# Performance work log

Measured on AMD Instinct MI355X. Metric: run time of the kernel, lower is better.

The kernel has to match this reference:

```python
import jax, jax.numpy as jnp
from jax import lax

D_MODEL = 1024
BATCH = 8
SEQ = 2048
DEPTH = 2
DEC_BATCH = 128
DEC_SEQ = 1
PAST_LEN = 16384

N_MIXERS = 4
D_MIX = D_MODEL
D_GROUP = D_MIX // N_MIXERS
D_IN_PROJ = 8 * D_GROUP
GMLP_HEADS = 4
GMLP_HEAD_DIM = D_GROUP // GMLP_HEADS
CHUNK = 128
CONF_WIDTH = 31
SC_WIDTH = 3
POOL_WINDOWS = (2, 4, 8, 16)
POOL_GROUPS = len(POOL_WINDOWS)
POOL_GROUP_DIM = D_GROUP // POOL_GROUPS
POOL_BUF = max(POOL_WINDOWS) - 1
MEM_LEN = 256
XATTN_HEADS = 4
XATTN_HEAD_DIM = D_MODEL // XATTN_HEADS
D_FF = 4 * D_MODEL
EPS = 1e-6


def rms_norm(x, g):
    xf = x.astype(jnp.float32)
    y = xf * lax.rsqrt(jnp.mean(xf * xf, axis=-1, keepdims=True) + EPS)
    return (y * g.astype(jnp.float32)).astype(x.dtype)


def layer_norm(x, g, b):
    xf = x.astype(jnp.float32)
    xc = xf - jnp.mean(xf, axis=-1, keepdims=True)
    y = xc * lax.rsqrt(jnp.mean(xc * xc, axis=-1, keepdims=True) + EPS)
    return (y * g.astype(jnp.float32) + b.astype(jnp.float32)).astype(x.dtype)


def causal_depthwise_conv(buf, x, w):
    xx = jnp.concatenate([buf.astype(x.dtype), x], axis=1)
    out = lax.conv_general_dilated(xx, w[:, None, :].astype(x.dtype), window_strides=(1,), padding='VALID',
                                   dimension_numbers=('NWC', 'WIO', 'NWC'), feature_group_count=x.shape[-1])
    return out, xx[:, -(w.shape[0] - 1):]


def chunk_spatial_gate(v, ws, bs):
    bsz, t, c = v.shape
    n_chunks = -(-t // CHUNK)
    vp = jnp.pad(v, ((0, 0), (0, n_chunks * CHUNK - t), (0, 0)))
    vp = vp.reshape(bsz, n_chunks, CHUNK, GMLP_HEADS, GMLP_HEAD_DIM)
    mask = jnp.tril(jnp.ones((CHUNK, CHUNK), dtype=bool))
    wsm = jnp.where(mask[None], ws, jnp.zeros_like(ws)).astype(v.dtype)
    z = jnp.einsum('hts,bcshd->bcthd', wsm, vp) + bs.T.astype(v.dtype)[None, None, :, :, None]
    return z.reshape(bsz, n_chunks * CHUNK, c)[:, :t]


def multiscale_pool(buf, x, pos0, w_pool, scale):
    bsz, t, c = x.shape
    xx = jnp.concatenate([buf.astype(x.dtype), x], axis=1)
    cs = jnp.cumsum(xx.astype(jnp.float32), axis=1)
    cs = jnp.concatenate([jnp.zeros((bsz, 1, c), jnp.float32), cs], axis=1)
    ends = cs[:, POOL_BUF + 1:POOL_BUF + 1 + t]
    pos = pos0 + jnp.arange(t, dtype=jnp.int32)
    outs = []
    for g, w in enumerate(POOL_WINDOWS):
        lo, hi = g * POOL_GROUP_DIM, (g + 1) * POOL_GROUP_DIM
        starts = cs[:, POOL_BUF + 1 - w:POOL_BUF + 1 - w + t, lo:hi]
        cnt = jnp.minimum(w, pos + 1).astype(jnp.float32)[None, :, None]
        outs.append((ends[..., lo:hi] - starts) / cnt)
    pooled = (jnp.concatenate(outs, axis=-1) - x.astype(jnp.float32)).astype(x.dtype)
    pooled = pooled.reshape(bsz, t, POOL_GROUPS, POOL_GROUP_DIM)
    y = jnp.einsum('btgc,gcd->btgd', pooled, w_pool).reshape(bsz, t, c) * scale
    return y, xx[:, -POOL_BUF:]


def token_mixers(h, buf_glu, buf_short, buf_pool, pos0, w_in, gmlp_ln_g, gmlp_ln_b, gmlp_ws, gmlp_bs,
                 conf_dw, conf_dw_b, conf_ln_g, conf_ln_b, sc_dw, pool_w, pool_scale, mix_out_g, w_out):
    bsz, t, _ = h.shape
    z = h @ w_in
    u, v, glu_a, glu_g, sc_b, sc_c, sc_x, pool_x = jnp.split(z, 8, axis=-1)
    vn = layer_norm(v, gmlp_ln_g, gmlp_ln_b)
    y_a = u * chunk_spatial_gate(vn, gmlp_ws, gmlp_bs)
    glu = glu_a * jax.nn.sigmoid(glu_g)
    conv_b, new_glu = causal_depthwise_conv(buf_glu, glu, conf_dw)
    y_b = jax.nn.silu(layer_norm(conv_b + conf_dw_b, conf_ln_g, conf_ln_b))
    conv_c, new_short = causal_depthwise_conv(buf_short, sc_c * sc_x, sc_dw)
    y_c = sc_b * conv_c
    y_d, new_pool = multiscale_pool(buf_pool, pool_x, pos0, pool_w, pool_scale)
    y = jnp.stack([y_a, y_b, y_c, y_d], axis=2)
    y = rms_norm(y, mix_out_g.reshape(N_MIXERS, D_GROUP)).reshape(bsz, t, D_MIX)
    return y @ w_out, vn, new_glu, new_short, new_pool


def mem_kv(mem, g_mem, w_k, w_v):
    bsz = mem.shape[0]
    m = rms_norm(mem, g_mem)
    k = (m @ w_k).reshape(bsz, MEM_LEN, XATTN_HEADS, XATTN_HEAD_DIM)
    v = (m @ w_v).reshape(bsz, MEM_LEN, XATTN_HEADS, XATTN_HEAD_DIM)
    return k, v


def cross_attend(h, k, v, w_q, w_o):
    bsz, t, _ = h.shape
    q = (h @ w_q).reshape(bsz, t, XATTN_HEADS, XATTN_HEAD_DIM)
    s = jnp.einsum('bthd,bmhd->bhtm', q, k.astype(h.dtype)).astype(jnp.float32) * (XATTN_HEAD_DIM ** -0.5)
    p = jax.nn.softmax(s, axis=-1).astype(h.dtype)
    o = jnp.einsum('bhtm,bmhd->bthd', p, v.astype(h.dtype)).reshape(bsz, t, XATTN_HEADS * XATTN_HEAD_DIM)
    return o @ w_o


def sq_relu_mlp(h, w1, w2):
    a = jax.nn.relu(h @ w1)
    return (a * a) @ w2


def nrm(k, shape, scale):
    return jax.random.normal(k, shape, jnp.float32) * scale


def gain(k, shape):
    return 1.0 + 0.02 * jax.random.normal(k, shape, jnp.float32)


def setup_inputs(seed: int = 0) -> dict:
    key = jax.random.key(seed)
    ks = jax.random.split(key, 33)
    hd = XATTN_HEADS * XATTN_HEAD_DIM
    return {
        'x_prompt': nrm(ks[0], (BATCH, SEQ, D_MODEL), 1.0),
        'x_sample': nrm(ks[1], (DEC_BATCH, DEC_SEQ, D_MODEL), 1.0),
        'mem_prompt': nrm(ks[2], (BATCH, MEM_LEN, D_MODEL), 1.0),
        'cache_mem_k': nrm(ks[3], (DEPTH, DEC_BATCH, MEM_LEN, XATTN_HEADS, XATTN_HEAD_DIM), 1.0),
        'cache_mem_v': nrm(ks[4], (DEPTH, DEC_BATCH, MEM_LEN, XATTN_HEADS, XATTN_HEAD_DIM), 1.0),
        'state_conv_glu': nrm(ks[5], (DEPTH, DEC_BATCH, CONF_WIDTH - 1, D_GROUP), 0.5),
        'state_conv_short': nrm(ks[6], (DEPTH, DEC_BATCH, SC_WIDTH - 1, D_GROUP), 0.5),
        'state_pool': nrm(ks[7], (DEPTH, DEC_BATCH, POOL_BUF, D_GROUP), 1.0),
        'norm_mix': gain(ks[8], (DEPTH, D_MODEL)),
        'w_in': nrm(ks[9], (DEPTH, D_MODEL, D_IN_PROJ), D_MODEL ** -0.5),
        'gmlp_ln_g': gain(ks[10], (DEPTH, D_GROUP)),
        'gmlp_ln_b': nrm(ks[11], (DEPTH, D_GROUP), 0.02),
        'gmlp_ws': nrm(ks[12], (DEPTH, GMLP_HEADS, CHUNK, CHUNK), 0.5 * CHUNK ** -0.5),
        'gmlp_bs': gain(ks[13], (DEPTH, GMLP_HEADS, CHUNK)),
        'conf_dw': nrm(ks[14], (DEPTH, CONF_WIDTH, D_GROUP), CONF_WIDTH ** -0.5),
        'conf_dw_b': nrm(ks[15], (DEPTH, D_GROUP), 0.02),
        'conf_ln_g': gain(ks[16], (DEPTH, D_GROUP)),
        'conf_ln_b': nrm(ks[17], (DEPTH, D_GROUP), 0.02),
        'sc_dw': nrm(ks[18], (DEPTH, SC_WIDTH, D_GROUP), SC_WIDTH ** -0.5),
        'pool_w': nrm(ks[19], (DEPTH, POOL_GROUPS, POOL_GROUP_DIM, POOL_GROUP_DIM), POOL_GROUP_DIM ** -0.5),
        'pool_scale': gain(ks[20], (DEPTH, D_GROUP)),
        'mix_out_g': gain(ks[21], (DEPTH, D_MIX)),
        'w_out': nrm(ks[22], (DEPTH, D_MIX, D_MODEL), D_MIX ** -0.5),
        'norm_xattn': gain(ks[23], (DEPTH, D_MODEL)),
        'norm_mem': gain(ks[24], (DEPTH, D_MODEL)),
        'w_xq': nrm(ks[25], (DEPTH, D_MODEL, hd), D_MODEL ** -0.5),
        'w_xk': nrm(ks[26], (DEPTH, D_MODEL, hd), D_MODEL ** -0.5),
        'w_xv': nrm(ks[27], (DEPTH, D_MODEL, hd), D_MODEL ** -0.5),
        'w_xo': nrm(ks[28], (DEPTH, hd, D_MODEL), hd ** -0.5),
        'norm_ffn': gain(ks[29], (DEPTH, D_MODEL)),
        'w_ff1': nrm(ks[30], (DEPTH, D_MODEL, D_FF), D_MODEL ** -0.5),
        'w_ff2': nrm(ks[31], (DEPTH, D_FF, D_MODEL), D_FF ** -0.5),
        'norm_final': gain(ks[32], (D_MODEL,)),
    }


def reference(x_prompt, x_sample, mem_prompt, cache_mem_k, cache_mem_v, state_conv_glu, state_conv_short,
              state_pool, norm_mix, w_in, gmlp_ln_g, gmlp_ln_b, gmlp_ws, gmlp_bs, conf_dw, conf_dw_b,
              conf_ln_g, conf_ln_b, sc_dw, pool_w, pool_scale, mix_out_g, w_out, norm_xattn, norm_mem,
              w_xq, w_xk, w_xv, w_xo, norm_ffn, w_ff1, w_ff2, norm_final):
    xp, xs = x_prompt, x_sample
    bp = xp.shape[0]
    mk_p, mv_p, glu_p, glu_s, sh_p, sh_s, pl_p, pl_s, v_s = [], [], [], [], [], [], [], [], []
    for l in range(DEPTH):
        mix_l = (w_in[l], gmlp_ln_g[l], gmlp_ln_b[l], gmlp_ws[l], gmlp_bs[l], conf_dw[l], conf_dw_b[l],
                 conf_ln_g[l], conf_ln_b[l], sc_dw[l], pool_w[l], pool_scale[l], mix_out_g[l], w_out[l])
        zb_glu = jnp.zeros((bp, CONF_WIDTH - 1, D_GROUP), xp.dtype)
        zb_sh = jnp.zeros((bp, SC_WIDTH - 1, D_GROUP), xp.dtype)
        zb_pl = jnp.zeros((bp, POOL_BUF, D_GROUP), xp.dtype)
        m_out, _, ng, nsh, npl = token_mixers(rms_norm(xp, norm_mix[l]), zb_glu, zb_sh, zb_pl, 0, *mix_l)
        xp = xp + m_out
        k_p, v_p = mem_kv(mem_prompt, norm_mem[l], w_xk[l], w_xv[l])
        xp = xp + cross_attend(rms_norm(xp, norm_xattn[l]), k_p, v_p, w_xq[l], w_xo[l])
        xp = xp + sq_relu_mlp(rms_norm(xp, norm_ffn[l]), w_ff1[l], w_ff2[l])
        mk_p.append(k_p); mv_p.append(v_p); glu_p.append(ng); sh_p.append(nsh); pl_p.append(npl)
        m_out, vn_s, ng, nsh, npl = token_mixers(rms_norm(xs, norm_mix[l]), state_conv_glu[l],
                                                 state_conv_short[l], state_pool[l], PAST_LEN, *mix_l)
        xs = xs + m_out
        xs = xs + cross_attend(rms_norm(xs, norm_xattn[l]), cache_mem_k[l], cache_mem_v[l], w_xq[l], w_xo[l])
        xs = xs + sq_relu_mlp(rms_norm(xs, norm_ffn[l]), w_ff1[l], w_ff2[l])
        glu_s.append(ng); sh_s.append(nsh); pl_s.append(npl); v_s.append(vn_s)
    y_prompt = rms_norm(xp, norm_final)
    y_sample = rms_norm(xs, norm_final)
    new_mem_k_prompt = jnp.stack(mk_p, axis=0)
    new_mem_v_prompt = jnp.stack(mv_p, axis=0)
    new_conv_glu_prompt = jnp.stack(glu_p, axis=0)
    new_conv_glu_sample = jnp.stack(glu_s, axis=0)
    new_conv_short_prompt = jnp.stack(sh_p, axis=0)
    new_conv_short_sample = jnp.stack(sh_s, axis=0)
    new_pool_prompt = jnp.stack(pl_p, axis=0)
    new_pool_sample = jnp.stack(pl_s, axis=0)
    new_gmlp_v_sample = jnp.stack(v_s, axis=0)
    return (y_prompt, y_sample, new_mem_k_prompt, new_mem_v_prompt, new_conv_glu_prompt, new_conv_glu_sample,
            new_conv_short_prompt, new_conv_short_sample, new_pool_prompt, new_pool_sample, new_gmlp_v_sample)
```

## Files before the change

### kernel.hip

```cpp
#define DUPMASK 0
#include <hip/hip_runtime.h>
#include <hip/hip_cooperative_groups.h>
#include <cstdio>
#include <cstdint>
namespace cg = cooperative_groups;
namespace pg8 {
#define PG8_LAS __attribute__((address_space(3)))
typedef unsigned short bf16_t;
typedef short bf16x8 __attribute__((ext_vector_type(8)));
typedef float f32x4 __attribute__((ext_vector_type(4)));
typedef unsigned u32x4 __attribute__((ext_vector_type(4)));
constexpr int BM = 256, BK = 64, HALF = 128, HTB = HALF * BK * 2  , STAGE_BYTES = 8 * HTB, NXCD = 8, WGM = 8;

__host__ __device__ __forceinline__ int lds_byte(int r, int c) { const int st = (r >> 4) * 2 + (c >> 5), rr = r & 15, cc = c & 31, ob = rr * 64 + cc * 2; return st * 1024 + (ob ^ (((ob >> 9) & 1) << 5)); }
__host__ __device__ __forceinline__ void stage_rc(int b, int& R, int& C) { const int st = b / 1024, sb = b % 1024, swz = sb ^ (((sb >> 9) & 1) << 5); R = (st >> 1) * 16 + swz / 64; C = (st & 1) * 32 + (swz % 64) / 2; }
__host__ __device__ __forceinline__ int perm32(int rho) { const int n = rho >> 4, i = rho & 15; return 8 * (i >> 2) + 4 * n + (i & 3); }

struct Unit { int pm, pn; };
struct Gemm { const bf16_t* A; const bf16_t* Bt; int M, N, K; };

struct StaticOrder {
    int nM, nN, nwg, G, c;
    __host__ __device__ void init(int M, int N, int G_, int c_) { nM = M / BM; nN = N / BM; nwg = nM * nN; G = G_; c = c_; }
    __host__ __device__ bool next(int i, Unit& u) const {
// ... 165 lines not shown
constexpr size_t O_YP = 0, O_YS = O_YP + (size_t)MP * DM, O_MK = O_YS + (size_t)NS * DM, O_MV = O_MK + (size_t)NL * MM * DM, O_GLUP = O_MV + (size_t)NL * MM * DM,
                 O_GLUS = O_GLUP + (size_t)NL * NB * 30 * DG, O_SHP = O_GLUS + (size_t)NL * NS * 30 * DG, O_SHS = O_SHP + (size_t)NL * NB * 2 * DG,
                 O_PLP = O_SHS + (size_t)NL * NS * 2 * DG, O_PLS = O_PLP + (size_t)NL * NB * 15 * DG, O_GV = O_PLS + (size_t)NL * NS * 15 * DG, O_END = O_GV + (size_t)NL * NS * DG;

enum { I_XP = 0, I_XS, I_MEM, I_CK, I_CV, I_SGLU, I_SSH, I_SPL, I_NMIX, I_WIN, I_LNG, I_LNB, I_GWS, I_GBS, I_CDW, I_CDWB, I_CLNG, I_CLNB, I_SCDW, I_PW, I_PSC, I_MOG, I_WOUT,
       I_NXA, I_NMEM, I_WQ, I_WK, I_WV, I_WO, I_NFF, I_WF1, I_WF2, I_NFIN, N_IN };

DI unsigned pk2(float lo, float hi) { f32x2_t v = {lo, hi}; bf16x2_t b = __builtin_convertvector(v, bf16x2_t); return __builtin_bit_cast(unsigned, b); }
DI float bf2f(unsigned short u) { return __uint_as_float((unsigned)u << 16); }
DI float bflo(unsigned u) { return __uint_as_float(u << 16); }
DI float bfhi(unsigned u) { return __uint_as_float(u & 0xffff0000u); }
DI f32x4 ld_bf4(const bf16_t* p) { const u32x2 w = *(const u32x2*)p; return (f32x4){bflo(w.x), bfhi(w.x), bflo(w.y), bfhi(w.y)}; }
DI void st_bf4(bf16_t* p, f32x4 v) { u32x2 w; w.x = pk2(v.x, v.y); w.y = pk2(v.z, v.w); *(u32x2*)p = w; }
DI float wave_sum(float v) {
#pragma unroll
    for (int o = 1; o < 64; o <<= 1) v += __shfl_xor(v, o);
    return v;
}
DI float hsum4(f32x4 v) { return (v.x + v.y) + (v.z + v.w); }
DI float hsq4(f32x4 v) { return (v.x * v.x + v.y * v.y) + (v.z * v.z + v.w * v.w); }
DI float sigmoidf_(float x) { return 1.0f / (1.0f + __expf(-x)); }
DI float row_rs(const float* ss16) {
    const f32x4* sp = (const f32x4*)ss16; const f32x4 a = sp[0], b = sp[1], c = sp[2], d = sp[3];
    const float s = (hsum4(a) + hsum4(b)) + (hsum4(c) + hsum4(d));
    return rsqrtf(s * (1.0f / DM) + EPS);
}

template <int MODE  > struct EpiScale {
    static constexpr bool PERM = true, AFTER_DRAIN = false;
    bf16_t* O; int ldc; const float* ss;
    DI void operator()(const f32x4 (&acc)[2][2][4][2], const pg8::Unit& u, int wr, int wc, int fr, int fq) const {
        const int row0 = u.pm * 256 + wr * 64 + fr, col0 = u.pn * 256 + wc * 32 + 8 * fq;
#pragma unroll
        for (int ai = 0; ai < 2; ++ai)
#pragma unroll
            for (int m = 0; m < 4; ++m) {
                const int row = row0 + ai * 128 + m * 16;
                float rs = row_rs(ss + (size_t)row * 16); if (MODE == 1) rs *= 0.0625f;
                bf16_t* rowp = O + (size_t)row * ldc + col0;
#pragma unroll
                for (int bj = 0; bj < 2; ++bj) {
                    f32x4 v0 = acc[ai][bj][m][0] * rs, v1 = acc[ai][bj][m][1] * rs;
                    if (MODE == 2) {
#pragma unroll
                        for (int j = 0; j < 4; ++j) { float a = fmaxf(v0[j], 0.f), b = fmaxf(v1[j], 0.f); v0[j] = a * a; v1[j] = b * b; }
                    }
                    u32x4 w; w.x = pk2(v0[0], v0[1]); w.y = pk2(v0[2], v0[3]); w.z = pk2(v1[0], v1[1]); w.w = pk2(v1[2], v1[3]);
                    *(u32x4*)(rowp + bj * 128) = w;
                }
            }
    }
};
struct EpiKV {
    static constexpr bool PERM = true, AFTER_DRAIN = false;
    const float* mss; float* outK; float* outV; bf16_t* KP; bf16_t* VT;
    DI void operator()(const f32x4 (&acc)[2][2][4][2], const pg8::Unit& u, int wr, int wc, int fr, int fq) const {
        const int l = u.pn >> 3, w8 = u.pn & 7, isV = w8 >> 2, h = w8 & 3, b = u.pm;
        const int row0 = u.pm * 256 + wr * 64 + fr, colh0 = h * 256 + wc * 32 + 8 * fq;
        float* outp = (isV ? outV : outK) + (size_t)l * MM * DM;
#pragma unroll
        for (int ai = 0; ai < 2; ++ai)
#pragma unroll
            for (int m = 0; m < 4; ++m) {
                const int row = row0 + ai * 128 + m * 16;
                const float rs = rsqrtf(mss[row] * (1.0f / DM) + EPS);
#pragma unroll
                for (int bj = 0; bj < 2; ++bj) {
                    const int colh = colh0 + bj * 128;
                    const f32x4 v0 = acc[ai][bj][m][0] * rs, v1 = acc[ai][bj][m][1] * rs;
                    *(f32x4*)(outp + (size_t)row * DM + colh) = v0; *(f32x4*)(outp + (size_t)row * DM + colh + 4) = v1;
                    if (!isV) {
                        u32x4 w; w.x = pk2(v0[0], v0[1]); w.y = pk2(v0[2], v0[3]); w.z = pk2(v1[0], v1[1]); w.w = pk2(v1[2], v1[3]);
                        *(u32x4*)(KP + ((size_t)l * MM + row) * DM + colh) = w;
                    } else {
                        bf16_t* vt = VT + ((size_t)((l * NB + b) * 4 + h) * 256 + (colh & 255)) * 256 + (row & 255);
#pragma unroll
                        for (int j = 0; j < 4; ++j) { vt[(size_t)j * 256] = (bf16_t)(pk2(v0[j], 0.f) & 0xffffu); vt[(size_t)(j + 4) * 256] = (bf16_t)(pk2(v1[j], 0.f) & 0xffffu); }
                    }
                }
            }
    }
};
struct EpiRes {
    static constexpr bool PERM = false, AFTER_DRAIN = false;
    const float* xold; float* xnew; bf16_t* xb; float* ss;
    DI void operator()(const f32x4 (&acc)[2][2][4][2], const pg8::Unit& u, int wr, int wc, int fr, int fq) const {
        const int row0 = u.pm * 256 + wr * 64 + fr, col0 = u.pn * 256 + wc * 32 + 4 * fq;
#pragma unroll
        for (int ai = 0; ai < 2; ++ai)
#pragma unroll
            for (int m = 0; m < 4; ++m) {
                const int row = row0 + ai * 128 + m * 16; const size_t off = (size_t)row * DM + col0;
                float sq = 0.f;
#pragma unroll
                for (int bj = 0; bj < 2; ++bj)
#pragma unroll
                    for (int n = 0; n < 2; ++n) {
                        const f32x4 o = *(const f32x4*)(xold + off + bj * 128 + n * 16) + acc[ai][bj][m][n];
                        *(f32x4*)(xnew + off + bj * 128 + n * 16) = o; st_bf4(xb + off + bj * 128 + n * 16, o); sq += hsq4(o);
                    }
                sq += __shfl_xor(sq, 16); sq += __shfl_xor(sq, 32);
                if (fq == 0) ss[(size_t)row * 16 + u.pn * 4 + wc] = sq;
                asm volatile("" ::: "memory");
            }
    }
};

template <int AMODE, bool SSQ> DI void sgemm_item(const float* A, int lda, const bf16_t* Bt, int ldb, int n0, int kbase, float* Out, int ldo, const float* ssq_in, float* ssq_out, int wave, int lane) {
    const int r = lane & 15, q = lane >> 4;
    const float* ap = A + (size_t)(16 * wave + r) * lda + kbase + 16 * q;
    const bf16_t* bp = Bt + (size_t)(n0 + r) * ldb + kbase + 16 * q;
    f32x4 av[4][4]; bf16x8 bv[4][2];
#pragma unroll
    for (int c = 0; c < 4; ++c) {
#pragma unroll
        for (int i = 0; i < 4; ++i) av[c][i] = *(const f32x4*)(ap + 64 * c + 4 * i);
        bv[c][0] = *(const bf16x8*)(bp + 64 * c); bv[c][1] = *(const bf16x8*)(bp + 64 * c + 8);
    }
    float rsA = 1.f; if (AMODE == 1) rsA = rsqrtf(ssq_in[16 * wave + r] * (1.0f / DM) + EPS);
    f32x4 acc = {0.f, 0.f, 0.f, 0.f}; float ssq = 0.f;
#pragma unroll
    for (int c = 0; c < 4; ++c) {
        if (AMODE == 1) {
#pragma unroll
            for (int i = 0; i < 4; ++i)
#pragma unroll
                for (int j = 0; j < 4; ++j) { const float t = fmaxf(av[c][i][j] * rsA, 0.f); av[c][i][j] = t * t; }
        }
        if (SSQ) ssq += (hsq4(av[c][0]) + hsq4(av[c][1])) + (hsq4(av[c][2]) + hsq4(av[c][3]));
        u32x4 p0, p1; p0.x = pk2(av[c][0].x, av[c][0].y); p0.y = pk2(av[c][0].z, av[c][0].w); p0.z = pk2(av[c][1].x, av[c][1].y); p0.w = pk2(av[c][1].z, av[c][1].w);
        p1.x = pk2(av[c][2].x, av[c][2].y); p1.y = pk2(av[c][2].z, av[c][2].w); p1.z = pk2(av[c][3].x, av[c][3].y); p1.w = pk2(av[c][3].z, av[c][3].w);
        acc = __builtin_amdgcn_mfma_f32_16x16x32_bf16(__builtin_bit_cast(bf16x8, p0), bv[c][0], acc, 0, 0, 0);
        acc = __builtin_amdgcn_mfma_f32_16x16x32_bf16(__builtin_bit_cast(bf16x8, p1), bv[c][1], acc, 0, 0, 0);
    }
    if (SSQ) { if (n0 == 0) { ssq += __shfl_xor(ssq, 16); ssq += __shfl_xor(ssq, 32); if (q == 0) unsafeAtomicAdd(ssq_out + 16 * wave + r, ssq); } }
#pragma unroll
    for (int j = 0; j < 4; ++j) unsafeAtomicAdd(Out + (size_t)(16 * wave + 4 * q + j) * ldo + n0 + r, acc[j]);
}
template <int AMODE, bool SSQ> DI void sgemm_phase(const float* A, int K, const bf16_t* Bt, int N, float* Out, const float* ssq_in, float* ssq_out, int bx, int G, int wave, int lane) {
    const int nsl = N / 16, nit = nsl * (K / 256);
    for (int it = bx; it < nit; it += G) { const int sl = it % nsl, kp = it / nsl; sgemm_item<AMODE, SSQ>(A, K, Bt, K, sl * 16, kp * 256, Out, N, ssq_in, ssq_out, wave, lane); }
}

DI void p0_transpose_item(const float* W, const float* g, int K, int N, bf16_t* WT, int row_off, LAS float* scr, int item, int lane) {
    const int nblk = N / 32, kb = item / nblk, nb = item % nblk, k0 = 64 * kb, n0 = 32 * nb;
#pragma unroll 8
    for (int i = 0; i < 32; ++i) { const int kk = 2 * i + (lane >> 5); const float gv = g ? g[k0 + kk] : 1.f; scr[kk * 33 + (lane & 31)] = W[(size_t)(k0 + kk) * N + n0 + (lane & 31)] * gv; }
    asm volatile("s_waitcnt lgkmcnt(0)" ::: "memory");
    const int c = lane & 7;
#pragma unroll
    for (int j = 0; j < 4; ++j) { const int n = (lane >> 3) + 8 * j; const LAS float* s = scr + (8 * c) * 33 + n;
        u32x4 o; o.x = pk2(s[0 * 33], s[1 * 33]); o.y = pk2(s[2 * 33], s[3 * 33]); o.z = pk2(s[4 * 33], s[5 * 33]); o.w = pk2(s[6 * 33], s[7 * 33]);
        *(u32x4*)(WT + (size_t)(row_off + n0 + n) * K + k0 + 8 * c) = o; }
    asm volatile("s_waitcnt lgkmcnt(0)" ::: "memory");
}
DI float row_to_bf16(const float* xrow, bf16_t* orow, int lane) {
    const f32x4* xr = (const f32x4*)xrow + lane; float s = 0.f;
#pragma unroll
    for (int j = 0; j < 4; ++j) { const f32x4 v = xr[64 * j]; s += hsq4(v); st_bf4(orow + 4 * lane + 256 * j, v); }
    return wave_sum(s);
}

struct Args { const float* in[N_IN]; float* out; unsigned char* ws; int ph_lo, ph_hi; };
typedef const __attribute__((address_space(4))) Args* AP;

DI void prologue(AP a, LAS unsigned char* lds, int wave, int lane) {
    unsigned char* ws = a->ws;
    LAS float* scr = (LAS float*)(lds + wave * 16384);
    const int gw = blockIdx.x * NWAVES + wave, NGW = gridDim.x * NWAVES;
    constexpr int IT_IN = 16 * 64, IT_SQ = 16 * 32, IT_F1 = 16 * 128, IT_F2 = 64 * 32, IT_L = IT_IN + 5 * IT_SQ + IT_F1 + IT_F2;
    for (int it = gw; it < NL * IT_L; it += NGW) {
        const int l = it / IT_L; int r = it % IT_L;
        unsigned char* wl = ws + WS_W + (size_t)l * W_LSTRIDE;
        if (r < IT_IN) { p0_transpose_item(a->in[I_WIN] + (size_t)l * DM * DIN, a->in[I_NMIX] + l * DM, DM, DIN, (bf16_t*)(wl + W_IN), 0, scr, r, lane); continue; } r -= IT_IN;
        if (r < IT_SQ) { p0_transpose_item(a->in[I_WOUT] + (size_t)l * DM * DM, nullptr, DM, DM, (bf16_t*)(wl + W_OUT), 0, scr, r, lane); continue; } r -= IT_SQ;
        if (r < IT_SQ) { p0_transpose_item(a->in[I_WQ] + (size_t)l * DM * DM, a->in[I_NXA] + l * DM, DM, DM, (bf16_t*)(wl + W_Q), 0, scr, r, lane); continue; } r -= IT_SQ;
        if (r < IT_SQ) { p0_transpose_item(a->in[I_WK] + (size_t)l * DM * DM, a->in[I_NMEM] + l * DM, DM, DM, (bf16_t*)(ws + WS_WKV), l * 2048, scr, r, lane); continue; } r -= IT_SQ;
        if (r < IT_SQ) { p0_transpose_item(a->in[I_WV] + (size_t)l * DM * DM, a->in[I_NMEM] + l * DM, DM, DM, (bf16_t*)(ws + WS_WKV), l * 2048 + 1024, scr, r, lane); continue; } r -= IT_SQ;
        if (r < IT_SQ) { p0_transpose_item(a->in[I_WO] + (size_t)l * DM * DM, nullptr, DM, DM, (bf16_t*)(wl + W_O), 0, scr, r, lane); continue; } r -= IT_SQ;
        if (r < IT_F1) { p0_transpose_item(a->in[I_WF1] + (size_t)l * DM * DFF, a->in[I_NFF] + l * DM, DM, DFF, (bf16_t*)(wl + W_F1), 0, scr, r, lane); continue; } r -= IT_F1;
        p0_transpose_item(a->in[I_WF2] + (size_t)l * DFF * DM, nullptr, DFF, DM, (bf16_t*)(wl + W_F2), 0, scr, r, lane);
    }
    {
        bf16_t* XB = (bf16_t*)(ws + WS_XB); float* SS = (float*)(ws + WS_SS);
        for (int m = gw; m < MP; m += NGW) { const float s = row_to_bf16(a->in[I_XP] + (size_t)m * DM, XB + (size_t)m * DM, lane); if (lane < 16) SS[(size_t)m * 16 + lane] = lane == 0 ? s : 0.f; }
        bf16_t* MB = (bf16_t*)(ws + WS_MEMB); float* MS = (float*)(ws + WS_MEMSS);
        for (int m = gw; m < MM; m += NGW) { const float s = row_to_bf16(a->in[I_MEM] + (size_t)m * DM, MB + (size_t)m * DM, lane); if (lane == 0) MS[m] = s; }
    }
    {
        const int gt = blockIdx.x * NTHR + wave * 64 + lane, NGT = gridDim.x * NTHR;
        for (int i = gt; i < NL * 4 * 128 * 128; i += NGT) { const int l = i >> 16, r = i & 65535, t = (r >> 7) & 127, s = r & 127;
            ((bf16_t*)(ws + WS_W + (size_t)l * W_LSTRIDE + W_GWS))[r] = (bf16_t)(pk2(s <= t ? a->in[I_GWS][i] : 0.f, 0.f) & 0xffffu); }
        for (int i = gt; i < NL * 4 * 64 * 64; i += NGT) { const int l = i >> 14, r = i & 16383, g = r >> 12, d = (r >> 6) & 63, c = r & 63;
            ((bf16_t*)(ws + WS_W + (size_t)l * W_LSTRIDE + W_PWT))[r] = (bf16_t)(pk2(a->in[I_PW][(size_t)l * 16384 + g * 4096 + c * 64 + d], 0.f) & 0xffffu); }
        for (int i = gt; i < NS * DM / 4; i += NGT) ((f32x4*)(ws + WS_XS))[i] = ((const f32x4*)a->in[I_XS])[i];
        for (int i = gt; i < (int)((WS_END - WS_ZS) / 16); i += NGT) ((f32x4*)(ws + WS_ZS))[i] = (f32x4){0.f, 0.f, 0.f, 0.f};
        for (int i = gt; i < NL * 3 * NS; i += NGT) ((float*)(ws + WS_SSQ))[i] = 0.f;
    }
}

#ifndef MIXP
#define MIXP 15
#endif
constexpr int VNT_P = 136;
constexpr int TT_OFF = 69632, TT_P = 260;
constexpr int CW_OFF = 96256;
constexpr int PL_P = 264;

DI void tt_rows_out(LAS unsigned char* lds, bf16_t* Yrow0, const float* mog, int wave, int lane) {
    const LAS float* TT = (const LAS float*)(lds + TT_OFF);
    const f32x4 g = *(const f32x4*)(mog + 4 * lane);
#pragma unroll
    for (int i = 0; i < 8; ++i) {
        const int tt = 8 * wave + i;
        const f32x4 v = *(const LAS f32x4*)(TT + tt * TT_P + 4 * lane);
        const float r = rsqrtf(wave_sum(hsq4(v)) * (1.0f / DG) + EPS);
        st_bf4(Yrow0 + (size_t)tt * DM + 4 * lane, v * r * g);
    }
}

DI void mixer_unit(AP a, int l, int uidx, LAS unsigned char* lds, int wave, int lane) {
    unsigned char* ws = a->ws;
    const int b = uidx >> 5, ju = uidx & 31, t0 = ju * 64, off = t0 & 127, tc = t0 - off;
    const size_t R0 = (size_t)b * SEQ + t0;
// ... 353 lines not shown
#define XB_TOPGEN   3392
#define XCD_BAR_WORDS 3456
#define XB_SPIN_CAP (1u << 18)
DI unsigned xb_ld(unsigned* p)              { return __hip_atomic_load(p, __ATOMIC_RELAXED, __HIP_MEMORY_SCOPE_AGENT); }
DI unsigned xb_add(unsigned* p, unsigned v) { return __hip_atomic_fetch_add(p, v, __ATOMIC_RELAXED, __HIP_MEMORY_SCOPE_AGENT); }
DI unsigned xb_xcc_id() { return (unsigned)__builtin_amdgcn_s_getreg((3 << 11) | 20) & 0xFu; }
#define XB_SPIN(cond, bar) do { unsigned _sp = 0; while (cond) { __builtin_amdgcn_s_sleep(1); \
    if ((++_sp & 255u) == 0u) { if (xb_ld(&(bar)[XB_TMO])) break; if (_sp > XB_SPIN_CAP) { atomicAdd(&(bar)[XB_TMO], 1u); break; } } } } while (0)
struct XcdBarrier { unsigned* bar; unsigned x; volatile LAS unsigned* st; };
DI XcdBarrier xcd_barrier_post(unsigned* bar, volatile LAS unsigned* st) {
    XcdBarrier b; b.bar = bar; b.x = xb_xcc_id(); b.st = st;
    if (threadIdx.x == 0) (void)xb_add(&bar[XB_XCNT(b.x)], 1u);
    return b;
}
DI void xcd_barrier_complete(unsigned* bar, unsigned x, unsigned& nloc, unsigned& nx) {
    const unsigned G = gridDim.x * gridDim.y * gridDim.z;
    unsigned sum, cnt, mine, sp = 0u;
    for (;;) {
        sum = 0u; cnt = 0u; mine = 0u;
#pragma unroll
        for (unsigned j = 0; j < 16; ++j) { const unsigned c = xb_ld(&bar[XB_XCNT(j)]); sum += c; cnt += (c > 0u) ? 1u : 0u; mine = (j == x) ? c : mine; }
        if (sum == G) break;
        __builtin_amdgcn_s_sleep(1);
        if ((++sp & 255u) == 0u) { if (xb_ld(&bar[XB_TMO])) break; if (sp > XB_SPIN_CAP) { atomicAdd(&bar[XB_TMO], 1u); break; } }
    }
    nloc = mine > 0u ? mine : 1u; nx = cnt > 0u ? cnt : 1u;
}
DI void xcd_barrier(const XcdBarrier& b) {
    asm volatile("s_waitcnt vmcnt(0)" ::: "memory");
    __syncthreads();
    if (threadIdx.x == 0) {
        unsigned* bar = b.bar;
        __builtin_amdgcn_s_waitcnt(0);
        unsigned nloc = b.st[0], nx = b.st[1];
        if (nloc == 0u) { xcd_barrier_complete(bar, b.x, nloc, nx); b.st[0] = nloc; b.st[1] = nx; }
        const unsigned old = xb_add(&bar[XB_XSUB(b.x)], 1u);
        const unsigned gen = old / nloc;
        if (old + 1u == (gen + 1u) * nloc) {
            __builtin_amdgcn_fence(__ATOMIC_RELEASE, "agent");
            asm volatile("s_waitcnt vmcnt(0)" ::: "memory");
            const unsigned og = xb_add(&bar[XB_TOP], 1u);
            const unsigned tg = og / nx;
            if (og + 1u == (tg + 1u) * nx) xb_add(&bar[XB_TOPGEN], 1u);
            else XB_SPIN(xb_ld(&bar[XB_TOPGEN]) == tg, bar);
            __builtin_amdgcn_fence(__ATOMIC_ACQUIRE, "agent");
            xb_add(&bar[XB_XGEN(b.x)], 1u);
            asm volatile("s_waitcnt vmcnt(0)" ::: "memory");
        } else {
            XB_SPIN(xb_ld(&bar[XB_XGEN(b.x)]) == gen, bar);
            __builtin_amdgcn_fence(__ATOMIC_ACQUIRE, "agent");
            asm volatile("s_waitcnt vmcnt(0)" ::: "memory");
        }
    }
    __syncthreads();
}

#ifndef PMASK
#define PMASK 0xffff
#endif
#ifndef DUPMASK
#define DUPMASK 0
#endif
constexpr int N_PHASES = 18;
__global__ void __launch_bounds__(NTHR, 2) fwd_kernel(Args a_) {
    extern __shared__ __attribute__((aligned(16))) unsigned char lds_raw[];
    LAS unsigned char* lds = (LAS unsigned char*)lds_raw;
    cg::grid_group grid = cg::this_grid();
    volatile LAS unsigned* MISC = (volatile LAS unsigned*)(lds + LDS_BYTES - 256);
    if (threadIdx.x < 32) MISC[threadIdx.x] = 0u;
    __syncthreads();
    const XcdBarrier xbar = xcd_barrier_post((unsigned*)(a_.ws + WS_CTL), MISC + 8);
    const int ph_lo = a_.ph_lo, ph_hi = a_.ph_hi;
    for (int ph = ph_lo; ph < ph_hi; ++ph) {
        AP a = (AP)__builtin_amdgcn_kernarg_segment_ptr();
        asm volatile("" : "+s"(a));
        int tid = threadIdx.x; asm volatile("" : "+v"(tid));
        const int lane = tid & 63, wave = __builtin_amdgcn_readfirstlane(tid >> 6);
        int bx = blockIdx.x; asm volatile("" : "+s"(bx));
        const int G = gridDim.x;
        unsigned char* ws = a->ws;
        bf16_t* XB = (bf16_t*)(ws + WS_XB); float* SS = (float*)(ws + WS_SS); float* XF = a->out + O_YP;
        float* XS = (float*)(ws + WS_XS); float* YS = (float*)(ws + WS_YS); float* OS = (float*)(ws + WS_OS);
        if (ph == 0) {
            if (PMASK & 1) prologue(a, lds, wave, lane);
        } else if (ph == N_PHASES - 1) { if (PMASK & 2) {
            const int gw = bx * NWAVES + wave, NGW = G * NWAVES;
            const float* gf = a->in[I_NFIN];
            for (int m = gw; m < MP + NS; m += NGW) {
                if (m < MP) {
                    const float rs = row_rs(SS + (size_t)m * 16); f32x4* xr = (f32x4*)(XF + (size_t)m * DM) + lane;
#pragma unroll
                    for (int j = 0; j < 4; ++j) xr[64 * j] = xr[64 * j] * rs * ((const f32x4*)gf)[lane + 64 * j];
                } else {
                    const int s = m - MP; const f32x4* xr = (const f32x4*)(XS + (size_t)s * DM) + lane; f32x4 v[4]; float sq = 0.f;
#pragma unroll
                    for (int j = 0; j < 4; ++j) { v[j] = xr[64 * j]; sq += hsq4(v[j]); }
                    const float rs = rsqrtf(wave_sum(sq) * (1.0f / DM) + EPS);
                    f32x4* yo = (f32x4*)(a->out + O_YS + (size_t)s * DM) + lane;
#pragma unroll
                    for (int j = 0; j < 4; ++j) yo[64 * j] = v[j] * rs * ((const f32x4*)gf)[lane + 64 * j];
                }
            }
        } } else {
            const int l = (ph - 1) >> 3, sub = (ph - 1) & 7;
            unsigned char* wl = ws + WS_W + (size_t)l * W_LSTRIDE;
            pg8::StaticOrder S;
            if (sub == 0) { if (PMASK & 4) {
                { pg8::Gemm g{XB, (const bf16_t*)(wl + W_IN), MP, DIN, DM}; S.init(MP, DIN, G, bx);
                  EpiScale<0> E{(bf16_t*)(ws + WS_Z), DIN, SS};
                  pg8::gemm_phase<EpiScale<0>, pg8::StaticOrder, true, true>(lds, g, S, E); }
                if (l == 0) { pg8::Gemm g{(const bf16_t*)(ws + WS_MEMB), (const bf16_t*)(ws + WS_WKV), MM, 4096, DM}; S.init(MM, 4096, G, bx);
                  EpiKV E{(const float*)(ws + WS_MEMSS), a->out + O_MK, a->out + O_MV, (bf16_t*)(ws + WS_KP), (bf16_t*)(ws + WS_VT)};
                  pg8::gemm_phase<EpiKV, pg8::StaticOrder, true, true>(lds, g, S, E); }
                sgemm_phase<0, true>(XS, DM, (const bf16_t*)(wl + W_IN), DIN, (float*)(ws + WS_ZS) + (size_t)l * NS * DIN, nullptr, (float*)(ws + WS_SSQ) + (l * 3 + 0) * NS, bx, G, wave, lane);
            } } else if (sub == 1) {
                for (int rep = 0; rep < ((DUPMASK & 4) ? 2 : 1); ++rep) for (int u = bx; u < 256; u += G) mixer_unit(a, l, u, lds, wave, lane);
                { const int gwr = (G - 1 - bx) * NWAVES + wave; if ((PMASK & 16) && gwr < NS) mixer_sample(a, l, gwr, lds, wave, lane); }
            } else if (sub == 2 || sub == 5 || sub == 7) { if (PMASK & 32) {
                const bf16_t* A = (const bf16_t*)(ws + (sub == 2 ? WS_Y : sub == 5 ? WS_O : WS_H));
                const bf16_t* Bt = (const bf16_t*)(wl + (sub == 2 ? W_OUT : sub == 5 ? W_O : W_F2));
                const int K = sub == 7 ? DFF : DM;
                pg8::Gemm g{A, Bt, MP, DM, K}; S.init(MP, DM, G, bx);
                EpiRes E{(l == 0 && sub == 2) ? a->in[I_XP] : XF, XF, XB, SS};
                pg8::gemm_phase<EpiRes, pg8::StaticOrder, true, true>(lds, g, S, E);
                if (sub == 7) sgemm_phase<1, false>((const float*)(ws + WS_HS) + (size_t)l * NS * DFF, DFF, Bt, DM, XS, (const float*)(ws + WS_SSQ) + (l * 3 + 2) * NS, nullptr, bx, G, wave, lane);
                else sgemm_phase<0, false>(sub == 2 ? YS : OS, DM, Bt, DM, XS, nullptr, nullptr, bx, G, wave, lane);
            } } else if (sub == 3) { if (PMASK & 64) {
                pg8::Gemm g{XB, (const bf16_t*)(wl + W_Q), MP, DM, DM}; S.init(MP, DM, G, bx);
                EpiScale<1> E{(bf16_t*)(ws + WS_Q), DM, SS};
                pg8::gemm_phase<EpiScale<1>, pg8::StaticOrder, true, true>(lds, g, S, E);
                sgemm_phase<0, true>(XS, DM, (const bf16_t*)(wl + W_Q), DM, (float*)(ws + WS_QS) + (size_t)l * NS * DM, nullptr, (float*)(ws + WS_SSQ) + (l * 3 + 1) * NS, bx, G, wave, lane);
            } } else if (sub == 4) {
                for (int rep = 0; rep < ((DUPMASK & 1) ? 2 : 1); ++rep) for (int u = bx; u < 256; u += G) attn_unit(a, l, u, wave, lane);
                for (int rep = 0; rep < ((DUPMASK & 2) ? 2 : 1); ++rep) for (int u = bx; u < 256; u += G) attn_sample_unit(a, l, u, lds, wave, lane);
            } else { if (PMASK & 512) {
                pg8::Gemm g{XB, (const bf16_t*)(wl + W_F1), MP, DFF, DM}; S.init(MP, DFF, G, bx);
                EpiScale<2> E{(bf16_t*)(ws + WS_H), DFF, SS};
                for (int rep = 0; rep < ((DUPMASK & 32) ? 2 : 1); ++rep) pg8::gemm_phase<EpiScale<2>, pg8::StaticOrder, true, true>(lds, g, S, E);
                sgemm_phase<0, true>(XS, DM, (const bf16_t*)(wl + W_F1), DFF, (float*)(ws + WS_HS) + (size_t)l * NS * DFF, nullptr, (float*)(ws + WS_SSQ) + (l * 3 + 2) * NS, bx, G, wave, lane);
            } }
        }
        if (ph + 1 < ph_hi) { if (ph >= N_PHASES) grid.sync();   else xcd_barrier(xbar); }
    }
}

#ifndef N_LAUNCH_MODE
#define N_LAUNCH_MODE 1
#endif
extern "C" void kernel_launch(void* const* d_in, const int* in_sizes, int n_in, void* d_out, int out_size, void* d_ws, size_t ws_size, hipStream_t stream) {
    static int grid = 0;
    if (grid == 0) {
        if (n_in != N_IN || (size_t)out_size != O_END || ws_size < WS_END + 2 * MiB) { fprintf(stderr, "kernel_launch: unexpected sizes n_in %d out %d ws %zu\n", n_in, out_size, ws_size); grid = -1; return; }
        int dev = 0, cus = 0, per_cu = 0;
        if (hipGetDevice(&dev) != hipSuccess || hipDeviceGetAttribute(&cus, hipDeviceAttributeMultiprocessorCount, dev) != hipSuccess) { grid = -1; return; }
        if (hipFuncSetAttribute((const void*)fwd_kernel, hipFuncAttributeMaxDynamicSharedMemorySize, LDS_BYTES) != hipSuccess) { fprintf(stderr, "kernel_launch: hipFuncSetAttribute failed\n"); grid = -1; return; }
        if (hipOccupancyMaxActiveBlocksPerMultiprocessor(&per_cu, (const void*)fwd_kernel, NTHR, LDS_BYTES) != hipSuccess || per_cu < 1) { fprintf(stderr, "kernel_launch: occupancy query says %d\n", per_cu); per_cu = 1; }
        (void)hipGetLastError();
        grid = cus;
    }
    if (grid < 0) return;
    if (hipMemsetAsync((char*)d_ws + WS_CTL, 0, CTL_ZERO_BYTES, stream) != hipSuccess) { fprintf(stderr, "kernel_launch: memset failed\n"); return; }
    Args a{};
    for (int i = 0; i < N_IN; ++i) a.in[i] = (const float*)d_in[i];
    a.out = (float*)d_out; a.ws = (unsigned char*)d_ws;
#if N_LAUNCH_MODE == 1
    a.ph_lo = 0; a.ph_hi = N_PHASES;
    void* args[] = {&a};
    hipError_t e = hipLaunchCooperativeKernel((const void*)fwd_kernel, dim3(grid), dim3(NTHR), args, LDS_BYTES, stream);
    if (e != hipSuccess) fprintf(stderr, "cooperative launch failed: %s (grid %d)\n", hipGetErrorString(e), grid);
#else
    for (int ph = 0; ph < N_PHASES; ++ph) {
        a.ph_lo = ph; a.ph_hi = ph + 1;
        hipLaunchKernelGGL(fwd_kernel, dim3(grid), dim3(NTHR), LDS_BYTES, stream, a);
    }
#endif
}
```

Baseline: 1.985 ms.

## Keep prompt residual stream in bf16 only and widen sample GEMM slices

The residual epilogue no longer reads and writes an fp32 copy of the prompt activations. It adds the GEMM result onto the bf16 stream in place, using permuted 8-wide columns, and the final norm reads from the bf16 buffer. This removes the fp32 residual traffic but rounds the residual to bf16 after every add, which may cost accuracy. The small-batch sample GEMMs now process 2 or 4 column slices per item to reuse the A loads. The change also adds DUPMASK duplication hooks for probing and raises the workspace requirement.

```diff
diff --git a/kernel.hip b/kernel.hip
--- a/kernel.hip
+++ b/kernel.hip
@@ -271,23 +271,27 @@
     }
 };
 struct EpiRes {
-    static constexpr bool PERM = false, AFTER_DRAIN = false;
-    const float* xold; float* xnew; bf16_t* xb; float* ss;
+    static constexpr bool PERM = true, AFTER_DRAIN = false;
+    bf16_t* xb; float* ss;
     DI void operator()(const f32x4 (&acc)[2][2][4][2], const pg8::Unit& u, int wr, int wc, int fr, int fq) const {
-        const int row0 = u.pm * 256 + wr * 64 + fr, col0 = u.pn * 256 + wc * 32 + 4 * fq;
+        const int row0 = u.pm * 256 + wr * 64 + fr, col0 = u.pn * 256 + wc * 32 + 8 * fq;
 #pragma unroll
         for (int ai = 0; ai < 2; ++ai)
 #pragma unroll
             for (int m = 0; m < 4; ++m) {
-                const int row = row0 + ai * 128 + m * 16; const size_t off = (size_t)row * DM + col0;
+                const int row = row0 + ai * 128 + m * 16; bf16_t* rowp = xb + (size_t)row * DM + col0;
+                const u32x4 o0 = *(const u32x4*)rowp, o1 = *(const u32x4*)(rowp + 128);
                 float sq = 0.f;
 #pragma unroll
-                for (int bj = 0; bj < 2; ++bj)
-#pragma unroll
-                    for (int n = 0; n < 2; ++n) {
-                        const f32x4 o = *(const f32x4*)(xold + off + bj * 128 + n * 16) + acc[ai][bj][m][n];
-                        *(f32x4*)(xnew + off + bj * 128 + n * 16) = o; st_bf4(xb + off + bj * 128 + n * 16, o); sq += hsq4(o);
-                    }
+                for (int bj = 0; bj < 2; ++bj) {
+                    const u32x4 ov = bj ? o1 : o0;
+                    f32x4 v0 = acc[ai][bj][m][0], v1 = acc[ai][bj][m][1];
+                    v0.x += bflo(ov.x); v0.y += bfhi(ov.x); v0.z += bflo(ov.y); v0.w += bfhi(ov.y);
+                    v1.x += bflo(ov.z); v1.y += bfhi(ov.z); v1.z += bflo(ov.w); v1.w += bfhi(ov.w);
+                    sq += hsq4(v0) + hsq4(v1);
+                    u32x4 w; w.x = pk2(v0[0], v0[1]); w.y = pk2(v0[2], v0[3]); w.z = pk2(v1[0], v1[1]); w.w = pk2(v1[2], v1[3]);
+                    *(u32x4*)(rowp + bj * 128) = w;
+                }
                 sq += __shfl_xor(sq, 16); sq += __shfl_xor(sq, 32);
                 if (fq == 0) ss[(size_t)row * 16 + u.pn * 4 + wc] = sq;
                 asm volatile("" ::: "memory");
@@ -295,19 +299,23 @@
     }
 };
 
-template <int AMODE, bool SSQ> DI void sgemm_item(const float* A, int lda, const bf16_t* Bt, int ldb, int n0, int kbase, float* Out, int ldo, const float* ssq_in, float* ssq_out, int wave, int lane) {
+template <int AMODE, bool SSQ, int NSL> DI void sgemm_item(const float* A, int lda, const bf16_t* Bt, int ldb, int n0, int kbase, float* Out, int ldo, const float* ssq_in, float* ssq_out, int wave, int lane) {
     const int r = lane & 15, q = lane >> 4;
     const float* ap = A + (size_t)(16 * wave + r) * lda + kbase + 16 * q;
     const bf16_t* bp = Bt + (size_t)(n0 + r) * ldb + kbase + 16 * q;
-    f32x4 av[4][4]; bf16x8 bv[4][2];
-#pragma unroll
-    for (int c = 0; c < 4; ++c) {
+    f32x4 av[4][4]; bf16x8 bv[NSL][4][2];
+#pragma unroll
+    for (int c = 0; c < 4; ++c)
 #pragma unroll
         for (int i = 0; i < 4; ++i) av[c][i] = *(const f32x4*)(ap + 64 * c + 4 * i);
-        bv[c][0] = *(const bf16x8*)(bp + 64 * c); bv[c][1] = *(const bf16x8*)(bp + 64 * c + 8);
-    }
+#pragma unroll
+    for (int sl = 0; sl < NSL; ++sl)
+#pragma unroll
+        for (int c = 0; c < 4; ++c) { bv[sl][c][0] = *(const bf16x8*)(bp + (size_t)sl * 16 * ldb + 64 * c); bv[sl][c][1] = *(const bf16x8*)(bp + (size_t)sl * 16 * ldb + 64 * c + 8); }
     float rsA = 1.f; if (AMODE == 1) rsA = rsqrtf(ssq_in[16 * wave + r] * (1.0f / DM) + EPS);
-    f32x4 acc = {0.f, 0.f, 0.f, 0.f}; float ssq = 0.f;
+    f32x4 acc[NSL]; float ssq = 0.f;
+#pragma unroll
+    for (int sl = 0; sl < NSL; ++sl) acc[sl] = (f32x4){0.f, 0.f, 0.f, 0.f};
 #pragma unroll
     for (int c = 0; c < 4; ++c) {
         if (AMODE == 1) {
@@ -319,16 +327,25 @@
         if (SSQ) ssq += (hsq4(av[c][0]) + hsq4(av[c][1])) + (hsq4(av[c][2]) + hsq4(av[c][3]));
         u32x4 p0, p1; p0.x = pk2(av[c][0].x, av[c][0].y); p0.y = pk2(av[c][0].z, av[c][0].w); p0.z = pk2(av[c][1].x, av[c][1].y); p0.w = pk2(av[c][1].z, av[c][1].w);
         p1.x = pk2(av[c][2].x, av[c][2].y); p1.y = pk2(av[c][2].z, av[c][2].w); p1.z = pk2(av[c][3].x, av[c][3].y); p1.w = pk2(av[c][3].z, av[c][3].w);
-        acc = __builtin_amdgcn_mfma_f32_16x16x32_bf16(__builtin_bit_cast(bf16x8, p0), bv[c][0], acc, 0, 0, 0);
-        acc = __builtin_amdgcn_mfma_f32_16x16x32_bf16(__builtin_bit_cast(bf16x8, p1), bv[c][1], acc, 0, 0, 0);
+#pragma unroll
+        for (int sl = 0; sl < NSL; ++sl) {
+            acc[sl] = __builtin_amdgcn_mfma_f32_16x16x32_bf16(__builtin_bit_cast(bf16x8, p0), bv[sl][c][0], acc[sl], 0, 0, 0);
+            acc[sl] = __builtin_amdgcn_mfma_f32_16x16x32_bf16(__builtin_bit_cast(bf16x8, p1), bv[sl][c][1], acc[sl], 0, 0, 0);
+        }
     }
     if (SSQ) { if (n0 == 0) { ssq += __shfl_xor(ssq, 16); ssq += __shfl_xor(ssq, 32); if (q == 0) unsafeAtomicAdd(ssq_out + 16 * wave + r, ssq); } }
 #pragma unroll
-    for (int j = 0; j < 4; ++j) unsafeAtomicAdd(Out + (size_t)(16 * wave + 4 * q + j) * ldo + n0 + r, acc[j]);
-}
-template <int AMODE, bool SSQ> DI void sgemm_phase(const float* A, int K, const bf16_t* Bt, int N, float* Out, const float* ssq_in, float* ssq_out, int bx, int G, int wave, int lane) {
-    const int nsl = N / 16, nit = nsl * (K / 256);
-    for (int it = bx; it < nit; it += G) { const int sl = it % nsl, kp = it / nsl; sgemm_item<AMODE, SSQ>(A, K, Bt, K, sl * 16, kp * 256, Out, N, ssq_in, ssq_out, wave, lane); }
+    for (int sl = 0; sl < NSL; ++sl)
+#pragma unroll
+        for (int j = 0; j < 4; ++j) unsafeAtomicAdd(Out + (size_t)(16 * wave + 4 * q + j) * ldo + n0 + 16 * sl + r, acc[sl][j]);
+}
+template <int AMODE, bool SSQ, int NSL> DI void sgemm_phase(const float* A, int K, const bf16_t* Bt, int N, float* Out, const float* ssq_in, float* ssq_out, int bx, int G, int wave, int lane) {
+    const int ng = N / (16 * NSL), nit = ng * (K / 256);
+    for (int it = bx; it < nit; it += G) { const int sg = it % ng, kp = it / ng; sgemm_item<AMODE, SSQ, NSL>(A, K, Bt, K, sg * 16 * NSL, kp * 256, Out, N, ssq_in, ssq_out, wave, lane); }
+}
+template <int AMODE, bool SSQ, int NSL> DI void sgemm_phase_p(const float* A, int K, const bf16_t* Bt, int N, float* Out, const float* ssq_in, float* ssq_out, unsigned char* ws, int bx, int G, int wave, int lane) {
+    sgemm_phase<AMODE, SSQ, NSL>(A, K, Bt, N, Out, ssq_in, ssq_out, bx, G, wave, lane);
+    if (DUPMASK & 8) sgemm_phase<AMODE, SSQ, NSL>(A, K, Bt, N, (float*)(ws + WS_END), ssq_in, (float*)(ws + WS_END) + 1024 * 1024, bx, G, wave, lane);
 }
 
 DI void p0_transpose_item(const float* W, const float* g, int K, int N, bf16_t* WT, int row_off, LAS float* scr, int item, int lane) {
@@ -848,15 +865,15 @@
         bf16_t* XB = (bf16_t*)(ws + WS_XB); float* SS = (float*)(ws + WS_SS); float* XF = a->out + O_YP;
         float* XS = (float*)(ws + WS_XS); float* YS = (float*)(ws + WS_YS); float* OS = (float*)(ws + WS_OS);
         if (ph == 0) {
-            if (PMASK & 1) prologue(a, lds, wave, lane);
+            for (int rep = 0; rep < ((DUPMASK & 64) ? 2 : 1); ++rep) prologue(a, lds, wave, lane);
         } else if (ph == N_PHASES - 1) { if (PMASK & 2) {
             const int gw = bx * NWAVES + wave, NGW = G * NWAVES;
             const float* gf = a->in[I_NFIN];
             for (int m = gw; m < MP + NS; m += NGW) {
                 if (m < MP) {
-                    const float rs = row_rs(SS + (size_t)m * 16); f32x4* xr = (f32x4*)(XF + (size_t)m * DM) + lane;
-#pragma unroll
-                    for (int j = 0; j < 4; ++j) xr[64 * j] = xr[64 * j] * rs * ((const f32x4*)gf)[lane + 64 * j];
+                    const float rs = row_rs(SS + (size_t)m * 16); f32x4* yr = (f32x4*)(XF + (size_t)m * DM) + lane; const bf16_t* xr = XB + (size_t)m * DM + 4 * lane;
+#pragma unroll
+                    for (int j = 0; j < 4; ++j) yr[64 * j] = ld_bf4(xr + 256 * j) * rs * ((const f32x4*)gf)[lane + 64 * j];
                 } else {
                     const int s = m - MP; const f32x4* xr = (const f32x4*)(XS + (size_t)s * DM) + lane; f32x4 v[4]; float sq = 0.f;
 #pragma unroll
@@ -874,11 +891,11 @@
             if (sub == 0) { if (PMASK & 4) {
                 { pg8::Gemm g{XB, (const bf16_t*)(wl + W_IN), MP, DIN, DM}; S.init(MP, DIN, G, bx);
                   EpiScale<0> E{(bf16_t*)(ws + WS_Z), DIN, SS};
-                  pg8::gemm_phase<EpiScale<0>, pg8::StaticOrder, true, true>(lds, g, S, E); }
+                  for (int rep = 0; rep < ((DUPMASK & 256) ? 2 : 1); ++rep) pg8::gemm_phase<EpiScale<0>, pg8::StaticOrder, true, true>(lds, g, S, E); }
                 if (l == 0) { pg8::Gemm g{(const bf16_t*)(ws + WS_MEMB), (const bf16_t*)(ws + WS_WKV), MM, 4096, DM}; S.init(MM, 4096, G, bx);
                   EpiKV E{(const float*)(ws + WS_MEMSS), a->out + O_MK, a->out + O_MV, (bf16_t*)(ws + WS_KP), (bf16_t*)(ws + WS_VT)};
                   pg8::gemm_phase<EpiKV, pg8::StaticOrder, true, true>(lds, g, S, E); }
-                sgemm_phase<0, true>(XS, DM, (const bf16_t*)(wl + W_IN), DIN, (float*)(ws + WS_ZS) + (size_t)l * NS * DIN, nullptr, (float*)(ws + WS_SSQ) + (l * 3 + 0) * NS, bx, G, wave, lane);
+                sgemm_phase_p<0, true, 2>(XS, DM, (const bf16_t*)(wl + W_IN), DIN, (float*)(ws + WS_ZS) + (size_t)l * NS * DIN, nullptr, (float*)(ws + WS_SSQ) + (l * 3 + 0) * NS, ws, bx, G, wave, lane);
             } } else if (sub == 1) {
                 for (int rep = 0; rep < ((DUPMASK & 4) ? 2 : 1); ++rep) for (int u = bx; u < 256; u += G) mixer_unit(a, l, u, lds, wave, lane);
                 { const int gwr = (G - 1 - bx) * NWAVES + wave; if ((PMASK & 16) && gwr < NS) mixer_sample(a, l, gwr, lds, wave, lane); }
@@ -887,15 +904,16 @@
                 const bf16_t* Bt = (const bf16_t*)(wl + (sub == 2 ? W_OUT : sub == 5 ? W_O : W_F2));
                 const int K = sub == 7 ? DFF : DM;
                 pg8::Gemm g{A, Bt, MP, DM, K}; S.init(MP, DM, G, bx);
-                EpiRes E{(l == 0 && sub == 2) ? a->in[I_XP] : XF, XF, XB, SS};
+                EpiRes E{XB, SS};
                 pg8::gemm_phase<EpiRes, pg8::StaticOrder, true, true>(lds, g, S, E);
-                if (sub == 7) sgemm_phase<1, false>((const float*)(ws + WS_HS) + (size_t)l * NS * DFF, DFF, Bt, DM, XS, (const float*)(ws + WS_SSQ) + (l * 3 + 2) * NS, nullptr, bx, G, wave, lane);
-                else sgemm_phase<0, false>(sub == 2 ? YS : OS, DM, Bt, DM, XS, nullptr, nullptr, bx, G, wave, lane);
+
+                if (sub == 7) sgemm_phase_p<1, false, 2>((const float*)(ws + WS_HS) + (size_t)l * NS * DFF, DFF, Bt, DM, XS, (const float*)(ws + WS_SSQ) + (l * 3 + 2) * NS, nullptr, ws, bx, G, wave, lane);
+                else sgemm_phase_p<0, false, 1>(sub == 2 ? YS : OS, DM, Bt, DM, XS, nullptr, nullptr, ws, bx, G, wave, lane);
             } } else if (sub == 3) { if (PMASK & 64) {
                 pg8::Gemm g{XB, (const bf16_t*)(wl + W_Q), MP, DM, DM}; S.init(MP, DM, G, bx);
                 EpiScale<1> E{(bf16_t*)(ws + WS_Q), DM, SS};
-                pg8::gemm_phase<EpiScale<1>, pg8::StaticOrder, true, true>(lds, g, S, E);
-                sgemm_phase<0, true>(XS, DM, (const bf16_t*)(wl + W_Q), DM, (float*)(ws + WS_QS) + (size_t)l * NS * DM, nullptr, (float*)(ws + WS_SSQ) + (l * 3 + 1) * NS, bx, G, wave, lane);
+                for (int rep = 0; rep < ((DUPMASK & 512) ? 2 : 1); ++rep) pg8::gemm_phase<EpiScale<1>, pg8::StaticOrder, true, true>(lds, g, S, E);
+                sgemm_phase_p<0, true, 1>(XS, DM, (const bf16_t*)(wl + W_Q), DM, (float*)(ws + WS_QS) + (size_t)l * NS * DM, nullptr, (float*)(ws + WS_SSQ) + (l * 3 + 1) * NS, ws, bx, G, wave, lane);
             } } else if (sub == 4) {
                 for (int rep = 0; rep < ((DUPMASK & 1) ? 2 : 1); ++rep) for (int u = bx; u < 256; u += G) attn_unit(a, l, u, wave, lane);
                 for (int rep = 0; rep < ((DUPMASK & 2) ? 2 : 1); ++rep) for (int u = bx; u < 256; u += G) attn_sample_unit(a, l, u, lds, wave, lane);
@@ -903,10 +921,10 @@
                 pg8::Gemm g{XB, (const bf16_t*)(wl + W_F1), MP, DFF, DM}; S.init(MP, DFF, G, bx);
                 EpiScale<2> E{(bf16_t*)(ws + WS_H), DFF, SS};
                 for (int rep = 0; rep < ((DUPMASK & 32) ? 2 : 1); ++rep) pg8::gemm_phase<EpiScale<2>, pg8::StaticOrder, true, true>(lds, g, S, E);
-                sgemm_phase<0, true>(XS, DM, (const bf16_t*)(wl + W_F1), DFF, (float*)(ws + WS_HS) + (size_t)l * NS * DFF, nullptr, (float*)(ws + WS_SSQ) + (l * 3 + 2) * NS, bx, G, wave, lane);
+                sgemm_phase_p<0, true, 4>(XS, DM, (const bf16_t*)(wl + W_F1), DFF, (float*)(ws + WS_HS) + (size_t)l * NS * DFF, nullptr, (float*)(ws + WS_SSQ) + (l * 3 + 2) * NS, ws, bx, G, wave, lane);
             } }
         }
-        if (ph + 1 < ph_hi) { if (ph >= N_PHASES) grid.sync();   else xcd_barrier(xbar); }
+        if (ph + 1 < ph_hi) { if (ph >= N_PHASES) grid.sync();   else { xcd_barrier(xbar); if (DUPMASK & 16) xcd_barrier(xbar); } }
     }
 }
 
@@ -916,7 +934,7 @@
 extern "C" void kernel_launch(void* const* d_in, const int* in_sizes, int n_in, void* d_out, int out_size, void* d_ws, size_t ws_size, hipStream_t stream) {
     static int grid = 0;
     if (grid == 0) {
-        if (n_in != N_IN || (size_t)out_size != O_END || ws_size < WS_END + 2 * MiB) { fprintf(stderr, "kernel_launch: unexpected sizes n_in %d out %d ws %zu\n", n_in, out_size, ws_size); grid = -1; return; }
+        if (n_in != N_IN || (size_t)out_size != O_END || ws_size < WS_END + 106 * MiB) { fprintf(stderr, "kernel_launch: unexpected sizes n_in %d out %d ws %zu\n", n_in, out_size, ws_size); grid = -1; return; }
         int dev = 0, cus = 0, per_cu = 0;
         if (hipGetDevice(&dev) != hipSuccess || hipDeviceGetAttribute(&cus, hipDeviceAttributeMultiprocessorCount, dev) != hipSuccess) { grid = -1; return; }
         if (hipFuncSetAttribute((const void*)fwd_kernel, hipFuncAttributeMaxDynamicSharedMemorySize, LDS_BYTES) != hipSuccess) { fprintf(stderr, "kernel_launch: hipFuncSetAttribute failed\n"); grid = -1; return; }
```

Result: faster. 1.767 ms (-11.0%).
